# Kernel tuning notes

Measured on AMD Instinct MI355X. Metric: run time of the kernel, lower is better.

The kernel has to match this reference:

```python
"""Hybrid bidirectional encoder trunk, two layers, applied to two request batches with shared weights.

Layer 0 (even): macaron half SwiGLU -> [GQA (qk-RMSNorm, 2-D axial rotary) || MLA (low-rank q/kv, decoupled axial rotary key)]
                as parallel head groups behind one combined input projection and one output projection -> macaron half SwiGLU.
Layer 1 (odd):  macaron half SwiGLU -> multi-scale centred pooling mixer (windows 2/4/8/16) -> macaron half SwiGLU.
Every sub-layer uses sandwich RMSNorm (pre and post); the post-norm output is added to the residual (x1/2 for the FFN halves).

Inputs:  x_prompt (BATCH, SEQ, D_MODEL), x_sample (DEC_BATCH, DEC_SEQ, D_MODEL), per-layer weights.
Outputs: (y_prompt (BATCH, SEQ, D_MODEL), y_sample (DEC_BATCH, DEC_SEQ, D_MODEL)).
"""
import jax, jax.numpy as jnp
from jax import lax
import numpy as np

D_MODEL = 2048
BATCH = 2
SEQ = 8192
DEPTH = 2
DEC_BATCH = 4
DEC_SEQ = 8192

GRID_W = 64
Q_BLOCK = 128
D_FF = 5632
NORM_EPS = 1e-6
ROPE_BASE = 10000.0
A_HEADS = 8
A_KV_HEADS = 2
A_HEAD_DIM = 128
B_HEADS = 8
B_Q_LORA = 512
B_KV_LORA = 256
B_NOPE_DIM = 128
B_ROPE_DIM = 64
B_V_DIM = 128
POOL_WINDOWS = (2, 4, 8, 16)
POOL_GROUP = D_MODEL // 4
IN_SIZES = (A_HEADS * A_HEAD_DIM, A_KV_HEADS * A_HEAD_DIM, A_KV_HEADS * A_HEAD_DIM, B_Q_LORA, B_KV_LORA, B_ROPE_DIM)
IN_COLS = 1024 + 256 + 256 + 512 + 256 + 64
MIX_WIDTH = A_HEADS * A_HEAD_DIM + B_HEADS * B_V_DIM


def rms_norm(x, g):
    xf = x.astype(jnp.float32)
    y = xf * lax.rsqrt(jnp.mean(xf * xf, axis=-1, keepdims=True) + NORM_EPS)
    return (y * g.astype(jnp.float32)).astype(x.dtype)


def swiglu(x, w_gate, w_up, w_down):
    return (jax.nn.silu(x @ w_gate) * (x @ w_up)) @ w_down


def axial_rope_angles(seq_len, rot_dim):
    rows = seq_len // GRID_W
    row = jnp.repeat(jnp.arange(rows, dtype=jnp.float32), GRID_W)
    col = jnp.tile(jnp.arange(GRID_W, dtype=jnp.float32), rows)
    half = rot_dim // 2
    freqs = ROPE_BASE ** (-jnp.arange(0, half, 2, dtype=jnp.float32) / half)
    ang = jnp.concatenate([row[:, None] * freqs, col[:, None] * freqs], axis=-1)
    return jnp.cos(ang), jnp.sin(ang)


def apply_rope(x, cos, sin):
    xp = x.astype(jnp.float32).reshape(*x.shape[:-1], x.shape[-1] // 2, 2)
    x0, x1 = xp[..., 0], xp[..., 1]
    c = cos[None, :, None, :]
    s = sin[None, :, None, :]
    out = jnp.stack([x0 * c - x1 * s, x0 * s + x1 * c], axis=-1)
    return out.reshape(x.shape).astype(x.dtype)


def blocked_attention(q, k, v, scale):
    b, s, h, dq = q.shape
    hkv = k.shape[2]
    g = h // hkv
    dv = v.shape[-1]
    nb = s // Q_BLOCK
    qb = q.reshape(b, nb, Q_BLOCK, hkv, g, dq).transpose(1, 0, 2, 3, 4, 5)

    def one_block(qblk):
        sc = jnp.einsum('bqhgd,bkhd->bhgqk', qblk, k, preferred_element_type=jnp.float32) * scale
        p = jax.nn.softmax(sc, axis=-1).astype(v.dtype)
        return jnp.einsum('bhgqk,bkhe->bqhge', p, v)

    o = lax.map(one_block, qb)
    return o.transpose(1, 0, 2, 3, 4, 5).reshape(b, s, h * dv)


def parallel_attention_mixer(h, w_in, a_q_norm_g, a_k_norm_g, b_cq_norm_g, b_w_uq, b_ckv_norm_g, b_w_ukv, w_out, rope_a, rope_b):
    b, s, _ = h.shape
    offs = [int(v) for v in np.cumsum(IN_SIZES)[:-1]]
    qa, ka, va, cq, ckv, kr = jnp.split(h @ w_in, offs, axis=-1)
    cos_a, sin_a = rope_a
    qa = apply_rope(rms_norm(qa.reshape(b, s, A_HEADS, A_HEAD_DIM), a_q_norm_g), cos_a, sin_a)
    ka = apply_rope(rms_norm(ka.reshape(b, s, A_KV_HEADS, A_HEAD_DIM), a_k_norm_g), cos_a, sin_a)
    va = va.reshape(b, s, A_KV_HEADS, A_HEAD_DIM)
    oa = blocked_attention(qa, ka, va, A_HEAD_DIM ** -0.5)
    cos_b, sin_b = rope_b
    qb = (rms_norm(cq, b_cq_norm_g) @ b_w_uq).reshape(b, s, B_HEADS, B_NOPE_DIM + B_ROPE_DIM)
    q_nope, q_rope = qb[..., :B_NOPE_DIM], qb[..., B_NOPE_DIM:]
    q_rope = apply_rope(q_rope, cos_b, sin_b)
    kv = (rms_norm(ckv, b_ckv_norm_g) @ b_w_ukv).reshape(b, s, B_HEADS, B_NOPE_DIM + B_V_DIM)
    k_nope, vb = kv[..., :B_NOPE_DIM], kv[..., B_NOPE_DIM:]
    k_rope = apply_rope(kr[:, :, None, :], cos_b, sin_b)
    q_full = jnp.concatenate([q_nope, q_rope], axis=-1)
    k_full = jnp.concatenate([k_nope, jnp.broadcast_to(k_rope, (b, s, B_HEADS, B_ROPE_DIM))], axis=-1)
    ob = blocked_attention(q_full, k_full, vb, (B_NOPE_DIM + B_ROPE_DIM) ** -0.5)
    return jnp.concatenate([oa, ob], axis=-1) @ w_out


def multiscale_pool_mixer(h, pool_w, pool_scale):
    b, s, _ = h.shape
    t = jnp.arange(s)
    outs = []
    for gi, w in enumerate(POOL_WINDOWS):
        xf = h[..., gi * POOL_GROUP:(gi + 1) * POOL_GROUP].astype(jnp.float32)
        cs = jnp.concatenate([jnp.zeros((b, 1, POOL_GROUP), jnp.float32), jnp.cumsum(xf, axis=1)], axis=1)
        lo = jnp.clip(t - w // 2, 0, s)
        hi = jnp.clip(t + w // 2, 0, s)
        mean = (cs[:, hi] - cs[:, lo]) / (hi - lo).astype(jnp.float32)[None, :, None]
        pooled = (mean - xf).astype(h.dtype)
        outs.append(pooled @ pool_w[gi])
    return jnp.concatenate(outs, axis=-1) * pool_scale


def ffn_half(x, pre_g, w_gate, w_up, w_down, post_g):
    return x + 0.5 * rms_norm(swiglu(rms_norm(x, pre_g), w_gate, w_up, w_down), post_g)


def run_trunk(x, layers):
    s = x.shape[1]
    rope_a = axial_rope_angles(s, A_HEAD_DIM)
    rope_b = axial_rope_angles(s, B_ROPE_DIM)
    for i in range(DEPTH):
        p = layers[i]
        x = ffn_half(x, *p['ffn1'])
        pre_g, *mix_w, post_g = p['mix']
        hn = rms_norm(x, pre_g)
        if i % 2 == 0:
            m = parallel_attention_mixer(hn, *mix_w, rope_a, rope_b)
        else:
            m = multiscale_pool_mixer(hn, *mix_w)
        x = x + rms_norm(m, post_g)
        x = ffn_half(x, *p['ffn2'])
    return x


def setup_inputs(seed: int = 0) -> dict:
    key = jax.random.key(seed)
    ki = iter(jax.random.split(key, 64))

    def dense(shape, fan_in):
        return jax.random.normal(next(ki), shape, jnp.float32) * fan_in ** -0.5

    def gain(n):
        return 1.0 + 0.05 * jax.random.normal(next(ki), (n,), jnp.float32)

    def ffn(prefix):
        return {prefix + '_pre_g': gain(D_MODEL),
                prefix + '_w_gate': dense((D_MODEL, D_FF), D_MODEL),
                prefix + '_w_up': dense((D_MODEL, D_FF), D_MODEL),
                prefix + '_w_down': dense((D_FF, D_MODEL), D_FF),
                prefix + '_post_g': gain(D_MODEL)}

    d = {}
    d['x_prompt'] = jax.random.normal(next(ki), (BATCH, SEQ, D_MODEL), jnp.float32)
    d['x_sample'] = jax.random.normal(next(ki), (DEC_BATCH, DEC_SEQ, D_MODEL), jnp.float32)
    d.update(ffn('l0_ffn1'))
    d['l0_mix_pre_g'] = gain(D_MODEL)
    d['l0_w_in'] = dense((D_MODEL, IN_COLS), D_MODEL)
    d['l0_a_q_norm_g'] = gain(A_HEAD_DIM)
    d['l0_a_k_norm_g'] = gain(A_HEAD_DIM)
    d['l0_b_cq_norm_g'] = gain(B_Q_LORA)
    d['l0_b_w_uq'] = dense((B_Q_LORA, B_HEADS * (B_NOPE_DIM + B_ROPE_DIM)), B_Q_LORA)
    d['l0_b_ckv_norm_g'] = gain(B_KV_LORA)
    d['l0_b_w_ukv'] = dense((B_KV_LORA, B_HEADS * (B_NOPE_DIM + B_V_DIM)), B_KV_LORA)
    d['l0_w_out'] = dense((MIX_WIDTH, D_MODEL), MIX_WIDTH)
    d['l0_mix_post_g'] = gain(D_MODEL)
    d.update(ffn('l0_ffn2'))
    d.update(ffn('l1_ffn1'))
    d['l1_mix_pre_g'] = gain(D_MODEL)
    d['l1_pool_w'] = dense((len(POOL_WINDOWS), POOL_GROUP, POOL_GROUP), POOL_GROUP)
    d['l1_pool_scale'] = 1.0 + 0.1 * jax.random.normal(next(ki), (D_MODEL,), jnp.float32)
    d['l1_mix_post_g'] = gain(D_MODEL)
    d.update(ffn('l1_ffn2'))
    return d


def reference(x_prompt, x_sample,
              l0_ffn1_pre_g, l0_ffn1_w_gate, l0_ffn1_w_up, l0_ffn1_w_down, l0_ffn1_post_g,
              l0_mix_pre_g, l0_w_in, l0_a_q_norm_g, l0_a_k_norm_g, l0_b_cq_norm_g, l0_b_w_uq,
              l0_b_ckv_norm_g, l0_b_w_ukv, l0_w_out, l0_mix_post_g,
              l0_ffn2_pre_g, l0_ffn2_w_gate, l0_ffn2_w_up, l0_ffn2_w_down, l0_ffn2_post_g,
              l1_ffn1_pre_g, l1_ffn1_w_gate, l1_ffn1_w_up, l1_ffn1_w_down, l1_ffn1_post_g,
              l1_mix_pre_g, l1_pool_w, l1_pool_scale, l1_mix_post_g,
              l1_ffn2_pre_g, l1_ffn2_w_gate, l1_ffn2_w_up, l1_ffn2_w_down, l1_ffn2_post_g):
    layers = [
        {'ffn1': (l0_ffn1_pre_g, l0_ffn1_w_gate, l0_ffn1_w_up, l0_ffn1_w_down, l0_ffn1_post_g),
         'mix': (l0_mix_pre_g, l0_w_in, l0_a_q_norm_g, l0_a_k_norm_g, l0_b_cq_norm_g, l0_b_w_uq,
                 l0_b_ckv_norm_g, l0_b_w_ukv, l0_w_out, l0_mix_post_g),
         'ffn2': (l0_ffn2_pre_g, l0_ffn2_w_gate, l0_ffn2_w_up, l0_ffn2_w_down, l0_ffn2_post_g)},
        {'ffn1': (l1_ffn1_pre_g, l1_ffn1_w_gate, l1_ffn1_w_up, l1_ffn1_w_down, l1_ffn1_post_g),
         'mix': (l1_mix_pre_g, l1_pool_w, l1_pool_scale, l1_mix_post_g),
         'ffn2': (l1_ffn2_pre_g, l1_ffn2_w_gate, l1_ffn2_w_up, l1_ffn2_w_down, l1_ffn2_post_g)},
    ]
    y_prompt = run_trunk(x_prompt, layers)
    y_sample = run_trunk(x_sample, layers)
    return (y_prompt, y_sample)
```

## Files before the change

kernel.hip:

```cpp
#include <hip/hip_runtime.h>
#include <hip/hip_cooperative_groups.h>
#include <cstdio>
#include <cstdint>
namespace cg = cooperative_groups;

#define LAS __attribute__((address_space(3)))
typedef unsigned short bf16_t;
typedef short bf16x8 __attribute__((ext_vector_type(8)));
typedef short s16x4 __attribute__((ext_vector_type(4)));
typedef float f32x4 __attribute__((ext_vector_type(4)));
typedef float f32x16 __attribute__((ext_vector_type(16)));
typedef unsigned u32x4 __attribute__((ext_vector_type(4)));
typedef unsigned u32x2 __attribute__((ext_vector_type(2)));

constexpr int T = 49152, DM = 2048, DFF = 5632, SEQ = 8192, NPROMPT = 16384;
constexpr float EPS = 1e-6f;
constexpr size_t MiB = 1u << 20;
constexpr size_t FFN_W_BYTES = 66 * MiB, WGU_BYTES = 44 * MiB;
constexpr size_t WS_W3 = 1 * MiB;
constexpr size_t OUT_MIXW = 198 * MiB;
constexpr size_t OFF_WIN = 0, OFF_WUQ = 10 * MiB, OFF_WUKV = OFF_WUQ + 3 * MiB / 2, OFF_WOUT = OFF_WUKV + 1 * MiB, OFF_WPOOL = OFF_WOUT + 8 * MiB;
constexpr size_t WS_XN = 67 * MiB;
constexpr size_t WS_X16 = 259 * MiB;
constexpr size_t WS_H = 451 * MiB;
constexpr size_t WS_QQ = WS_H, WS_PB = WS_H + 288 * MiB, WS_MIX = WS_H + 288 * MiB, WS_POOL = WS_H;
constexpr size_t WS_END = 979 * MiB;
constexpr int LDQQ = 3072, LDPB = 1024;

__device__ __forceinline__ unsigned cvt_pk_bf16(float lo, float hi) { unsigned r; asm volatile("v_cvt_pk_bf16_f32 %0, %1, %2" : "=v"(r) : "v"(lo), "v"(hi)); return r; }
typedef float f32x2_t __attribute__((ext_vector_type(2))); typedef __bf16 bf16x2_t __attribute__((ext_vector_type(2)));
__device__ __forceinline__ unsigned cvt_pk_s(float lo, float hi) { f32x2_t v = {lo, hi}; bf16x2_t b = __builtin_convertvector(v, bf16x2_t); return __builtin_bit_cast(unsigned, b); }
__device__ __forceinline__ float bflo(unsigned w) { return __uint_as_float(w << 16); }
__device__ __forceinline__ float bfhi(unsigned w) { return __uint_as_float(w & 0xffff0000u); }
__device__ __forceinline__ int opaque_tid() { int t = threadIdx.x; asm volatile("" : "+v"(t)); return t; }
__device__ __forceinline__ float wave_sum(float v) {
#pragma unroll
    for (int o = 1; o < 64; o <<= 1) v += __shfl_xor(v, o);
    return v;
}

namespace pg8 {
constexpr int BM = 256, BK = 64, HALF = 128, HTB = HALF * BK * 2, STAGE_BYTES = 8 * HTB, NXCD = 8;
__host__ __device__ __forceinline__ int lds_byte(int r, int c) { const int st = (r >> 4) * 2 + (c >> 5), rr = r & 15, cc = c & 31, ob = rr * 64 + cc * 2; return st * 1024 + (ob ^ (((ob >> 9) & 1) << 5)); }
__host__ __device__ __forceinline__ void stage_rc(int b, int& R, int& C) { const int st = b / 1024, sb = b % 1024, swz = sb ^ (((sb >> 9) & 1) << 5); R = (st >> 1) * 16 + swz / 64; C = (st & 1) * 32 + (swz % 64) / 2; }
__host__ __device__ __forceinline__ int perm32(int rho) { const int n = rho >> 4, i = rho & 15; return 8 * (i >> 2) + 4 * n + (i & 3); }

struct Unit { int pm, pn; };
struct Gemm { const bf16_t* A; const bf16_t* Bt; int lda, ldb, M, N, K, agrp; };

struct StaticOrder {
    int nM, nN, nwg, G, c, WGM;
    __device__ void init(int M, int N, int G_, int c_, int wgm = 8) { nM = M / BM; nN = N / BM; nwg = nM * nN; G = G_; c = c_; WGM = wgm; }
    __device__ bool next(int i, Unit& u) const {
        const long L = (long)i * G + c; if (L >= nwg) return false;
        int wgid = (int)L; { const int q = nwg / NXCD, r = nwg % NXCD, xcd = wgid % NXCD, off = wgid / NXCD; wgid = (xcd < r ? xcd * (q + 1) : r * (q + 1) + (xcd - r) * q) + off; }
        const int nig = WGM * nN, gid = wgid / nig, fm = gid * WGM, gsz = (nM - fm) < WGM ? (nM - fm) : WGM;
        u.pm = fm + ((wgid % nig) % gsz); u.pn = (wgid % nig) / gsz; return true;
    }
};

struct EpiBf16 {
    static constexpr bool PERM = true;
    bf16_t* O; int ldc; int coloff; int mode; bf16_t* O2; int ldc2;
    __device__ __forceinline__ void operator()(const f32x4 (&acc)[2][2][4][2], const Unit& u, int wr, int wc, int fr, int fq) const {
        const int row0 = u.pm * BM + wr * 64 + fr; int colt = u.pn * BM + coloff; bf16_t* base = O; int ld = ldc;
        if (mode == 1) { if (u.pn < 4) colt = u.pn * 256; else if (u.pn < 6) colt = 2560 + (u.pn - 4) * 256; else { base = O2; ld = ldc2; colt = (u.pn - 6) * 256; } }
        const int col0 = colt + wc * 32 + 8 * fq;
#pragma unroll
        for (int ai = 0; ai < 2; ++ai)
#pragma unroll
            for (int m = 0; m < 4; ++m) { bf16_t* rowp = base + (size_t)(row0 + ai * HALF + m * 16) * ld + col0;
#pragma unroll
                for (int bj = 0; bj < 2; ++bj) { const f32x4 v0 = acc[ai][bj][m][0], v1 = acc[ai][bj][m][1];
                    u32x4 w; w.x = cvt_pk_s(v0[0], v0[1]); w.y = cvt_pk_s(v0[2], v0[3]); w.z = cvt_pk_s(v1[0], v1[1]); w.w = cvt_pk_s(v1[2], v1[3]);
                    *(u32x4*)(rowp + bj * HALF) = w; } }
    }
};
__device__ __forceinline__ float silu_mul(float g, float u) { return g * __builtin_amdgcn_rcpf(1.0f + __builtin_amdgcn_exp2f(-1.4426950408889634f * g)) * u; }
struct EpiSwiGLU {
    static constexpr bool PERM = true;
    bf16_t* O; int ldc;
    __device__ __forceinline__ void operator()(const f32x4 (&acc)[2][2][4][2], const Unit& u, int wr, int wc, int fr, int fq) const {
        const int row0 = u.pm * BM + wr * 64 + fr; const int col0 = u.pn * HALF + wc * 32 + 8 * fq;
#pragma unroll
        for (int ai = 0; ai < 2; ++ai)
#pragma unroll
            for (int m = 0; m < 4; ++m) { bf16_t* rowp = O + (size_t)(row0 + ai * HALF + m * 16) * ldc + col0;
                const f32x4 g0 = acc[ai][0][m][0], g1 = acc[ai][0][m][1], u0 = acc[ai][1][m][0], u1 = acc[ai][1][m][1];
                const f32x4 a0 = g0 * -1.4426950408889634f, a1 = g1 * -1.4426950408889634f;
                f32x4 e0, e1;
                e0[0] = __builtin_amdgcn_exp2f(a0[0]); e0[1] = __builtin_amdgcn_exp2f(a0[1]); e0[2] = __builtin_amdgcn_exp2f(a0[2]); e0[3] = __builtin_amdgcn_exp2f(a0[3]);
                e1[0] = __builtin_amdgcn_exp2f(a1[0]); e1[1] = __builtin_amdgcn_exp2f(a1[1]); e1[2] = __builtin_amdgcn_exp2f(a1[2]); e1[3] = __builtin_amdgcn_exp2f(a1[3]);
                const f32x4 d0 = e0 + 1.0f, d1 = e1 + 1.0f; const f32x4 t0 = g0 * u0, t1 = g1 * u1;
                f32x4 r0, r1;
                r0[0] = __builtin_amdgcn_rcpf(d0[0]); r0[1] = __builtin_amdgcn_rcpf(d0[1]); r0[2] = __builtin_amdgcn_rcpf(d0[2]); r0[3] = __builtin_amdgcn_rcpf(d0[3]);
                r1[0] = __builtin_amdgcn_rcpf(d1[0]); r1[1] = __builtin_amdgcn_rcpf(d1[1]); r1[2] = __builtin_amdgcn_rcpf(d1[2]); r1[3] = __builtin_amdgcn_rcpf(d1[3]);
// ... 308 lines not shown
            if (og + 1u == (tg + 1u) * nx) xb_add(&bar[XB_TOPGEN], 1u);
            else XB_SPIN(xb_ld(&bar[XB_TOPGEN]) == tg, bar);
            __builtin_amdgcn_fence(__ATOMIC_ACQUIRE, "agent");
            xb_add(&bar[XB_XGEN(x)], 1u);
            asm volatile("s_waitcnt vmcnt(0)" ::: "memory");
        } else {
            XB_SPIN(xb_ld(&bar[XB_XGEN(x)]) == gen, bar);
            __builtin_amdgcn_fence(__ATOMIC_ACQUIRE, "agent");
            asm volatile("s_waitcnt vmcnt(0)" ::: "memory");
        }
    }
    __syncthreads();
}

struct Params { const float* in[36]; float* out; unsigned char* ws; long ph_lo, ph_hi; };
constexpr int LDS_BYTES = 163840;

__device__ __forceinline__ int transpose_dst(int mode, int n0) {
    if (mode == 1) return (n0 >> 7) * 256 + (n0 & 127);
    if (mode == 2) return (n0 >> 7) * 256 + 128 + (n0 & 127);
    if (mode == 3) { const int h = n0 / 192, d0 = n0 % 192; return d0 < 128 ? h * 128 + d0 : 1024 + h * 64 + (d0 - 128); }
    return n0;
}
__device__ __forceinline__ void transpose_matrix(const float* W, int K, int N, bf16_t* WT, int ldt, int mode, int gw, int NGW, int lane, float wscale = 1.0f) {
    constexpr int NI = 4;
    const int nblk = N / 32, nitems = (K / 64) * nblk; const int kg = lane >> 3, nq = lane & 7;
    for (int it0 = gw; it0 < nitems; it0 += NGW * NI) {
        f32x4 v[NI][8];
#pragma unroll
        for (int q = 0; q < NI; ++q) { const int it = it0 + q * NGW; if (it < nitems) { const int kb = it / nblk, nb = it % nblk;
#pragma unroll
            for (int i = 0; i < 8; ++i) v[q][i] = *(const f32x4*)(W + (size_t)(64 * kb + 8 * kg + i) * N + 32 * nb + 4 * nq); } }
#pragma unroll
        for (int q = 0; q < NI; ++q) { const int it = it0 + q * NGW; if (it < nitems) { const int kb = it / nblk, nb = it % nblk, dst = transpose_dst(mode, 32 * nb);
#pragma unroll
            for (int c = 0; c < 4; ++c) { u32x4 o; o.x = cvt_pk_bf16(v[q][0][c] * wscale, v[q][1][c] * wscale); o.y = cvt_pk_bf16(v[q][2][c] * wscale, v[q][3][c] * wscale); o.z = cvt_pk_bf16(v[q][4][c] * wscale, v[q][5][c] * wscale); o.w = cvt_pk_bf16(v[q][6][c] * wscale, v[q][7][c] * wscale);
                *(u32x4*)(WT + (size_t)(dst + 4 * nq + c) * ldt + 64 * kb + 8 * kg) = o; } } }
    }
}
__device__ __forceinline__ const float* xin_row(const Params& p, int r) { return r < NPROMPT ? p.in[0] + (size_t)r * DM : p.in[1] + (size_t)(r - NPROMPT) * DM; }

__device__ __forceinline__ void prenorm_rows(const Params& p, const float* g, bf16_t* XN, int gw, int NGW, int lane) {
    f32x4 gg[8];
#pragma unroll
    for (int j = 0; j < 4; ++j) { gg[2 * j] = *(const f32x4*)(g + j * 512 + lane * 8); gg[2 * j + 1] = *(const f32x4*)(g + j * 512 + lane * 8 + 4); }
    for (int r0 = gw; r0 < T; r0 += 2 * NGW) {
        int rr[2]; rr[0] = r0; rr[1] = (r0 + NGW < T) ? r0 + NGW : r0;
        f32x4 v[2][8];
#pragma unroll
        for (int k = 0; k < 2; ++k) { const float* xr = xin_row(p, rr[k]);
#pragma unroll
            for (int j = 0; j < 4; ++j) { v[k][2 * j] = *(const f32x4*)(xr + j * 512 + lane * 8); v[k][2 * j + 1] = *(const f32x4*)(xr + j * 512 + lane * 8 + 4); } }
#pragma unroll
        for (int k = 0; k < 2; ++k) { float ss = 0.f;
#pragma unroll
            for (int j = 0; j < 8; ++j) ss += (v[k][j].x * v[k][j].x + v[k][j].y * v[k][j].y) + (v[k][j].z * v[k][j].z + v[k][j].w * v[k][j].w);
            const float rstd = rsqrtf(wave_sum(ss) * (1.f / DM) + EPS);
#pragma unroll
            for (int j = 0; j < 4; ++j) { const f32x4 a = v[k][2 * j] * rstd * gg[2 * j], b = v[k][2 * j + 1] * rstd * gg[2 * j + 1];
// ... 1 lines not shown
                *(u32x4*)(XN + (size_t)rr[k] * DM + j * 512 + lane * 8) = w; } }
    }
}
__device__ __forceinline__ f32x4 ylo(const u32x4 w) { return (f32x4){bflo(w.x), bfhi(w.x), bflo(w.y), bfhi(w.y)}; }
__device__ __forceinline__ f32x4 yhi(const u32x4 w) { return (f32x4){bflo(w.z), bfhi(w.z), bflo(w.w), bfhi(w.w)}; }
__device__ __forceinline__ float sq4(const f32x4 t) { return (t.x * t.x + t.y * t.y) + (t.z * t.z + t.w * t.w); }
__device__ __forceinline__ void resid_rows(const Params& p, const bf16_t* Y, const float* cs, const float* post_g, float alpha, bool first, const float* next_g, bf16_t* XN, bf16_t* X16,
                                           int gw, int NGW, int lane) {
    const bool last = (next_g == nullptr);
    f32x4 pg[8], ng[8];
#pragma unroll
    for (int j = 0; j < 4; ++j) { pg[2 * j] = *(const f32x4*)(post_g + j * 512 + lane * 8); pg[2 * j + 1] = *(const f32x4*)(post_g + j * 512 + lane * 8 + 4); }
    if (cs) {
#pragma unroll
        for (int j = 0; j < 4; ++j) { pg[2 * j] *= *(const f32x4*)(cs + j * 512 + lane * 8); pg[2 * j + 1] *= *(const f32x4*)(cs + j * 512 + lane * 8 + 4); }
    }
    if (next_g) {
#pragma unroll
        for (int j = 0; j < 4; ++j) { ng[2 * j] = *(const f32x4*)(next_g + j * 512 + lane * 8); ng[2 * j + 1] = *(const f32x4*)(next_g + j * 512 + lane * 8 + 4); }
    }
    for (int r = gw; r < T; r += NGW) {
        u32x4 yw[4]; f32x4 xv[8];
#pragma unroll
        for (int j = 0; j < 4; ++j) yw[j] = __builtin_nontemporal_load((const u32x4*)(Y + (size_t)r * DM + j * 512 + lane * 8));
        if (first) { const float* xr = xin_row(p, r);
#pragma unroll
            for (int j = 0; j < 4; ++j) { xv[2 * j] = *(const f32x4*)(xr + j * 512 + lane * 8); xv[2 * j + 1] = *(const f32x4*)(xr + j * 512 + lane * 8 + 4); }
        } else { u32x4 xw[4];
#pragma unroll
            for (int j = 0; j < 4; ++j) xw[j] = __builtin_nontemporal_load((const u32x4*)(X16 + (size_t)r * DM + j * 512 + lane * 8));
#pragma unroll
            for (int j = 0; j < 4; ++j) { xv[2 * j] = ylo(xw[j]); xv[2 * j + 1] = yhi(xw[j]); }
        }
        float ss = 0.f;
        if (cs) {
#pragma unroll
            for (int j = 0; j < 4; ++j) ss += sq4(ylo(yw[j]) * *(const f32x4*)(cs + j * 512 + lane * 8)) + sq4(yhi(yw[j]) * *(const f32x4*)(cs + j * 512 + lane * 8 + 4));
        } else {
#pragma unroll
            for (int j = 0; j < 4; ++j) ss += sq4(ylo(yw[j])) + sq4(yhi(yw[j]));
        }
        const float rs = alpha * rsqrtf(wave_sum(ss) * (1.f / DM) + EPS); float ss2 = 0.f;
#pragma unroll
        for (int j = 0; j < 4; ++j) { xv[2 * j] += (ylo(yw[j]) * rs) * pg[2 * j]; xv[2 * j + 1] += (yhi(yw[j]) * rs) * pg[2 * j + 1]; ss2 += sq4(xv[2 * j]) + sq4(xv[2 * j + 1]); }
        if (last) { float* xo = p.out + (size_t)r * DM;
#pragma unroll
            for (int j = 0; j < 4; ++j) { __builtin_nontemporal_store(xv[2 * j], (f32x4*)(xo + j * 512 + lane * 8)); __builtin_nontemporal_store(xv[2 * j + 1], (f32x4*)(xo + j * 512 + lane * 8 + 4)); }
        } else {
#pragma unroll
            for (int j = 0; j < 4; ++j) { const f32x4 a = xv[2 * j], b = xv[2 * j + 1];
                u32x4 w; w.x = cvt_pk_bf16(a.x, a.y); w.y = cvt_pk_bf16(a.z, a.w); w.z = cvt_pk_bf16(b.x, b.y); w.w = cvt_pk_bf16(b.z, b.w);
                *(u32x4*)(X16 + (size_t)r * DM + j * 512 + lane * 8) = w; }
            const float r2 = rsqrtf(wave_sum(ss2) * (1.f / DM) + EPS);
#pragma unroll
            for (int j = 0; j < 4; ++j) { const f32x4 a = (xv[2 * j] * r2) * ng[2 * j], b = (xv[2 * j + 1] * r2) * ng[2 * j + 1];
                u32x4 w; w.x = cvt_pk_bf16(a.x, a.y); w.y = cvt_pk_bf16(a.z, a.w); w.z = cvt_pk_bf16(b.x, b.y); w.w = cvt_pk_bf16(b.z, b.w);
                *(u32x4*)(XN + (size_t)r * DM + j * 512 + lane * 8) = w; }
        }
    }
}
__device__ __forceinline__ void rope_cs(float ang, float& c, float& s) {
    float rev = ang * 0.15915494309189535f; rev -= rintf(rev);
    c = __builtin_amdgcn_cosf(rev); s = __builtin_amdgcn_sinf(rev);
}
__device__ __forceinline__ void qknorm_rows(const Params& p, bf16_t* QQ, bf16_t* PB, int gw, int NGW, int lane) {
    const float* gq = p.in[9]; const float* gk = p.in[10]; const float* gcq = p.in[11]; const float* gckv = p.in[13];
    const float gq0 = gq[2 * lane], gq1 = gq[2 * lane + 1], gk0 = gk[2 * lane], gk1 = gk[2 * lane + 1];
    float gc[12];
#pragma unroll
    for (int j = 0; j < 4; ++j) { gc[2 * j] = gcq[j * 128 + 2 * lane]; gc[2 * j + 1] = gcq[j * 128 + 2 * lane + 1]; }
#pragma unroll
    for (int j = 0; j < 2; ++j) { gc[8 + 2 * j] = gckv[j * 128 + 2 * lane]; gc[9 + 2 * j] = gckv[j * 128 + 2 * lane + 1]; }
    const float fA = __builtin_amdgcn_exp2f(-(float)(lane & 31) * (13.287712379549449f / 32.f));
    const float fB = __builtin_amdgcn_exp2f(-(float)(lane & 15) * (13.287712379549449f / 16.f));
    for (int r = gw; r < T; r += NGW) {
        const int s = r & (SEQ - 1), ri = s >> 6, ci = s & 63;
        bf16_t* q = QQ + (size_t)r * LDQQ; bf16_t* pb = PB + (size_t)r * LDPB;
        unsigned wq[10], wp[6], wk = 0u;
#pragma unroll
        for (int h = 0; h < 10; ++h) wq[h] = *(const unsigned*)(q + (h < 8 ? h * 128 : 2560 + (h - 8) * 128) + 2 * lane);
#pragma unroll
        for (int j = 0; j < 6; ++j) wp[j] = *(const unsigned*)(pb + j * 128 + 2 * lane);
        if (lane < 32) wk = *(const unsigned*)(pb + 768 + 2 * lane);
        float cA, sA, cB, sB; rope_cs((float)(lane < 32 ? ri : ci) * fA, cA, sA); rope_cs((float)((lane & 31) < 16 ? ri : ci) * fB, cB, sB);
        unsigned oq[10], op[6];
#pragma unroll
        for (int h = 0; h < 10; ++h) {
            float a = bflo(wq[h]), b = bfhi(wq[h]);
            const float rstd = rsqrtf(wave_sum(a * a + b * b) * (1.f / 128.f) + EPS);
            a = a * rstd * (h < 8 ? gq0 : gk0); b = b * rstd * (h < 8 ? gq1 : gk1);
            const float qs = h < 8 ? 0.12751743f : 1.0f;
            oq[h] = cvt_pk_bf16((a * cA - b * sA) * qs, (a * sA + b * cA) * qs);
        }
        { float ss = 0.f;
#pragma unroll
          for (int j = 0; j < 4; ++j) ss += bflo(wp[j]) * bflo(wp[j]) + bfhi(wp[j]) * bfhi(wp[j]);
          const float rstd = rsqrtf(wave_sum(ss) * (1.f / 512.f) + EPS);
#pragma unroll
          for (int j = 0; j < 4; ++j) op[j] = cvt_pk_bf16(bflo(wp[j]) * rstd * gc[2 * j], bfhi(wp[j]) * rstd * gc[2 * j + 1]); }
        { float ss = 0.f;
#pragma unroll
          for (int j = 4; j < 6; ++j) ss += bflo(wp[j]) * bflo(wp[j]) + bfhi(wp[j]) * bfhi(wp[j]);
          const float rstd = rsqrtf(wave_sum(ss) * (1.f / 256.f) + EPS);
#pragma unroll
          for (int j = 4; j < 6; ++j) op[j] = cvt_pk_bf16(bflo(wp[j]) * rstd * gc[2 * j], bfhi(wp[j]) * rstd * gc[2 * j + 1]); }
#pragma unroll
        for (int h = 0; h < 10; ++h) *(unsigned*)(q + (h < 8 ? h * 128 : 2560 + (h - 8) * 128) + 2 * lane) = oq[h];
#pragma unroll
        for (int j = 0; j < 6; ++j) *(unsigned*)(pb + j * 128 + 2 * lane) = op[j];
        if (lane < 32) { const float a = bflo(wk), b = bfhi(wk); *(unsigned*)(pb + 768 + 2 * lane) = cvt_pk_bf16(a * cB - b * sB, a * sB + b * cB); }
    }
}
__device__ __forceinline__ void qrope_rows(bf16_t* QQ, int gw, int NGW, int lane) {
    const float fB = __builtin_amdgcn_exp2f(-(float)(lane & 15) * (13.287712379549449f / 16.f));
    for (int r0 = gw; r0 < T; r0 += 2 * NGW) {
        unsigned w[2][4]; const int r1 = r0 + NGW;
#pragma unroll
        for (int j = 0; j < 4; ++j) { w[0][j] = *(const unsigned*)(QQ + (size_t)r0 * LDQQ + 2048 + j * 128 + 2 * lane); if (r1 < T) w[1][j] = *(const unsigned*)(QQ + (size_t)r1 * LDQQ + 2048 + j * 128 + 2 * lane); }
#pragma unroll
        for (int k = 0; k < 2; ++k) { const int r = k ? r1 : r0; if (r < T) {
            const int s = r & (SEQ - 1), ri = s >> 6, ci = s & 63;
            float cB, sB; rope_cs((float)((lane & 31) < 16 ? ri : ci) * fB, cB, sB);
#pragma unroll
            for (int j = 0; j < 4; ++j) { const float a = bflo(w[k][j]), b = bfhi(w[k][j]);
                *(unsigned*)(QQ + (size_t)r * LDQQ + 2048 + j * 128 + 2 * lane) = cvt_pk_bf16(a * cB - b * sB, a * sB + b * cB); } } }
    }
}
template <int J> __device__ __forceinline__ void pool_group(const bf16_t* XN, bf16_t* POOL, int r, int s, size_t base, int lane) {
    constexpr int hw = 1 << J, W = 2 * hw;
    const int lo = (s - hw) < 0 ? 0 : (s - hw), hi = (s + hw) > SEQ ? SEQ : (s + hw);
    u32x4 w[W];
#pragma unroll
    for (int i = 0; i < W; ++i) { int t = s - hw + i; t = t < 0 ? 0 : (t >= SEQ ? SEQ - 1 : t); w[i] = *(const u32x4*)(XN + (base + t) * DM + J * 512 + lane * 8); }
// ... 13 lines not shown
        pool_group<0>(XN, POOL, r, s, base, lane); pool_group<1>(XN, POOL, r, s, base, lane); pool_group<2>(XN, POOL, r, s, base, lane); pool_group<3>(XN, POOL, r, s, base, lane);
    }
}

#ifndef NDUP
#define NDUP 0
#define DUP_LIST {0}
#endif
__device__ __forceinline__ int slot_phase(int s) { constexpr int d[NDUP + 1] = DUP_LIST; int ph = s;
#pragma unroll
    for (int i = 0; i < NDUP; ++i) ph -= (s > d[i] + i) ? 1 : 0;
    return ph; }
enum { K_PRO = 0, K_GU, K_PLAIN, K_RESID, K_QKN, K_QROPE, K_ATT, K_POOL };
constexpr int NPHASE = 23;

__global__ void __launch_bounds__(512) mega_fwd(Params p) {
    extern __shared__ __attribute__((aligned(16))) unsigned char lds[];
    cg::grid_group grid = cg::this_grid();
    volatile LAS unsigned* xst = (volatile LAS unsigned*)((LAS unsigned char*)lds + LDS_BYTES - 64);
    if (threadIdx.x == 0) { xst[0] = 0u; xst[1] = 0u; (void)xb_add(&((unsigned*)p.ws)[XB_XCNT(xb_xcc_id())], 1u); }
    __syncthreads();
    for (int slot = (int)p.ph_lo; slot < (int)p.ph_hi; ++slot) {
        const int ph = slot_phase(slot);
        int G = gridDim.x, bx = blockIdx.x; asm volatile("" : "+s"(G), "+s"(bx));
        const int NGW = G * 8;
        size_t zoff = 0; asm volatile("" : "+s"(zoff));
        unsigned char* ws = p.ws + zoff;
        bf16_t* XN = (bf16_t*)(ws + WS_XN); bf16_t* Hb = (bf16_t*)(ws + WS_H); bf16_t* QQ = (bf16_t*)(ws + WS_QQ); bf16_t* PB = (bf16_t*)(ws + WS_PB);
        bf16_t* MIX = (bf16_t*)(ws + WS_MIX); bf16_t* POOL = (bf16_t*)(ws + WS_POOL); bf16_t* KVb = XN;
        unsigned char* ob = (unsigned char*)p.out + zoff;
        unsigned char* mixw = ob + OUT_MIXW;
        bf16_t* Win_t = (bf16_t*)(mixw + OFF_WIN); bf16_t* Wuq_t = (bf16_t*)(mixw + OFF_WUQ); bf16_t* Wukv_t = (bf16_t*)(mixw + OFF_WUKV); bf16_t* Wout_t = (bf16_t*)(mixw + OFF_WOUT); bf16_t* Wpool_t = (bf16_t*)(mixw + OFF_WPOOL);
        bf16_t* X16 = (bf16_t*)(ws + WS_X16);
        int kind = K_PRO, fs = 0, ngemm = 1;
        const int tid = opaque_tid(), lane = tid & 63, wave = __builtin_amdgcn_readfirstlane(tid >> 6), gw = bx * 8 + wave;
        if (ph == 0) kind = K_PRO;
        else if (ph == 1 || ph == 11 || ph == 14 || ph == 20) { kind = K_GU; fs = ph == 1 ? 0 : ph == 11 ? 1 : ph == 14 ? 2 : 3; }
        else if (ph == 2 || ph == 12 || ph == 15 || ph == 21) { kind = K_PLAIN; fs = ph == 2 ? 0 : ph == 12 ? 1 : ph == 15 ? 2 : 3; }
        else if (ph == 3 || ph == 13 || ph == 16 || ph == 22 || ph == 10 || ph == 19) kind = K_RESID;
        else if (ph == 4 || ph == 9 || ph == 18) kind = K_PLAIN;
        else if (ph == 6) { kind = K_PLAIN; ngemm = 2; }
        else if (ph == 5) kind = K_QKN;
        else if (ph == 7) kind = K_QROPE;
        else if (ph == 8) kind = K_ATT;
        else if (ph == 17) kind = K_POOL;

        if (kind == K_PRO) {
            for (int s = 0; s < 4; ++s) {
                const int b = s == 0 ? 2 : s == 1 ? 17 : s == 2 ? 22 : 31;
                unsigned char* wb = s < 3 ? ob + (size_t)s * FFN_W_BYTES : ws + WS_W3; bf16_t* Wgu = (bf16_t*)wb; bf16_t* Wd = (bf16_t*)(wb + WGU_BYTES);
                transpose_matrix(p.in[b + 1], DM, DFF, Wgu, DM, 1, gw, NGW, lane);
                transpose_matrix(p.in[b + 2], DM, DFF, Wgu, DM, 2, gw, NGW, lane);
                transpose_matrix(p.in[b + 3], DFF, DM, Wd, DFF, 0, gw, NGW, lane);
            }
            transpose_matrix(p.in[8], DM, 2368, Win_t, DM, 0, gw, NGW, lane);
            for (int i = gw * 64 + lane; i < (2560 - 2368) * DM / 8; i += NGW * 64) *(u32x4*)(Win_t + (size_t)2368 * DM + (size_t)i * 8) = (u32x4){0u, 0u, 0u, 0u};
            transpose_matrix(p.in[12], 512, 1536, Wuq_t, 512, 3, gw, NGW, lane, 0.10411755f);
            transpose_matrix(p.in[14], 256, 2048, Wukv_t, 256, 0, gw, NGW, lane);
            transpose_matrix(p.in[15], 2048, 2048, Wout_t, 2048, 0, gw, NGW, lane);
            for (int gi = 0; gi < 4; ++gi) transpose_matrix(p.in[28] + (size_t)gi * 512 * 512, 512, 512, Wpool_t + (size_t)gi * 512 * 512, 512, 0, gw, NGW, lane);
            prenorm_rows(p, p.in[2], XN, gw, NGW, lane);
        } else if (kind == K_GU) {
            bf16_t* Wgu = (bf16_t*)(fs < 3 ? ob + (size_t)fs * FFN_W_BYTES : ws + WS_W3);
            pg8::Gemm g{XN, Wgu, DM, DM, T, 2 * DFF, DM, 0}; pg8::StaticOrder S; S.init(T, 2 * DFF, G, bx);
            pg8::EpiSwiGLU E{Hb, DFF};
            pg8::gemm_phase<pg8::EpiSwiGLU>((LAS unsigned char*)lds, g, S, E);
        } else if (kind == K_PLAIN) {
            for (int q = 0; q < ngemm; ++q) {
                pg8::Gemm g; pg8::EpiBf16 E{nullptr, 0, 0, 0, nullptr, 0};
                if (ph == 4) { g = pg8::Gemm{XN, Win_t, DM, DM, T, 2560, DM, 0}; E = pg8::EpiBf16{QQ, LDQQ, 0, 1, PB, LDPB}; }
                else if (ph == 6 && q == 0) { g = pg8::Gemm{PB, Wuq_t, LDPB, 512, T, 1536, 512, 0}; E = pg8::EpiBf16{QQ, LDQQ, 1024, 0, nullptr, 0}; }
                else if (ph == 6) { g = pg8::Gemm{PB + 512, Wukv_t, LDPB, 256, T, 2048, 256, 0}; E = pg8::EpiBf16{KVb, DM, 0, 0, nullptr, 0}; }
                else if (ph == 9) { g = pg8::Gemm{QQ, Wout_t, LDQQ, DM, T, DM, DM, 0}; E = pg8::EpiBf16{MIX, DM, 0, 0, nullptr, 0}; }
                else if (ph == 18) { g = pg8::Gemm{POOL, Wpool_t, DM, 512, T, DM, 512, 2}; E = pg8::EpiBf16{MIX, DM, 0, 0, nullptr, 0}; }
                else { bf16_t* Wd = (bf16_t*)((fs < 3 ? ob + (size_t)fs * FFN_W_BYTES : ws + WS_W3) + WGU_BYTES); g = pg8::Gemm{Hb, Wd, DFF, DFF, T, DM, DFF, 0}; E = pg8::EpiBf16{XN, DM, 0, 0, nullptr, 0}; }
                pg8::StaticOrder S; S.init(T, g.N, G, bx, (g.N == DM) ? 4 : 8);
                pg8::gemm_phase<pg8::EpiBf16>((LAS unsigned char*)lds, g, S, E);
            }
        } else if (kind == K_RESID) {
            const bf16_t* Y; const float* cs = nullptr; const float* post; const float* next; float alpha = 0.5f; bool first = false;
            if (ph == 3) { Y = XN; post = p.in[6]; next = p.in[7]; first = true; }
            else if (ph == 10) { Y = MIX; post = p.in[16]; next = p.in[17]; alpha = 1.f; }
            else if (ph == 13) { Y = XN; post = p.in[21]; next = p.in[22]; }
            else if (ph == 16) { Y = XN; post = p.in[26]; next = p.in[27]; }
            else if (ph == 19) { Y = MIX; cs = p.in[29]; post = p.in[30]; next = p.in[31]; alpha = 1.f; }
            else { Y = XN; post = p.in[35]; next = nullptr; }
            resid_rows(p, Y, cs, post, alpha, first, next, XN, X16, gw, NGW, lane);
        } else if (kind == K_QKN) {
            qknorm_rows(p, QQ, PB, gw, NGW, lane);
        } else if (kind == K_QROPE) {
            qrope_rows(QQ, gw, NGW, lane);
        } else if (kind == K_ATT) {
            for (int u = bx; u < 3072; u += G) {
                const int mla = u / 1536, v = u % 1536, grp = v >> 8, w = v & 255, bh = grp * 8 + (w & 7), qb = w >> 3, b = bh >> 3, h = bh & 7;
                const size_t row0 = (size_t)b * SEQ, q0 = row0 + (size_t)qb * 256;
                if (!mla) {
                    att::attn_unit<false>(QQ + q0 * LDQQ + h * 128, nullptr, QQ + row0 * LDQQ + 2560 + (h >> 2) * 128, nullptr, QQ + row0 * LDQQ + 2816 + (h >> 2) * 128,
                                          QQ + q0 * LDQQ + h * 128, (char*)lds, (LAS unsigned char*)lds);
                } else {
                    att::attn_unit<true>(QQ + q0 * LDQQ + 1024 + h * 128, QQ + q0 * LDQQ + 2048 + h * 64, KVb + row0 * DM + h * 256, PB + row0 * LDPB + 768, KVb + row0 * DM + h * 256 + 128,
                                         QQ + q0 * LDQQ + 1024 + h * 128, (char*)lds, (LAS unsigned char*)lds);
                }
            }
        } else if (kind == K_POOL) {
            pool_rows(XN, POOL, gw, NGW, lane);
        }
        if (slot + 1 < (int)p.ph_hi) { if (slot == 0) grid.sync(); else xcd_barrier((unsigned*)ws, xst); }
    }
// ... 25 lines not shown
```

Before: 16.16 ms.

## Fuse MLA query rope into GEMM epilogue, fold pool scale into weights, vectorize qk-norm

```diff
diff --git a/kernel.hip b/kernel.hip
--- a/kernel.hip
+++ b/kernel.hip
@@ -39,6 +39,11 @@
     return v;
 }
 
+__device__ __forceinline__ void rope_cs(float ang, float& c, float& s) {
+    float rev = ang * 0.15915494309189535f; rev -= rintf(rev);
+    c = __builtin_amdgcn_cosf(rev); s = __builtin_amdgcn_sinf(rev);
+}
+
 namespace pg8 {
 constexpr int BM = 256, BK = 64, HALF = 128, HTB = HALF * BK * 2, STAGE_BYTES = 8 * HTB, NXCD = 8;
 __host__ __device__ __forceinline__ int lds_byte(int r, int c) { const int st = (r >> 4) * 2 + (c >> 5), rr = r & 15, cc = c & 31, ob = rr * 64 + cc * 2; return st * 1024 + (ob ^ (((ob >> 9) & 1) << 5)); }
@@ -66,12 +71,26 @@
         const int row0 = u.pm * BM + wr * 64 + fr; int colt = u.pn * BM + coloff; bf16_t* base = O; int ld = ldc;
         if (mode == 1) { if (u.pn < 4) colt = u.pn * 256; else if (u.pn < 6) colt = 2560 + (u.pn - 4) * 256; else { base = O2; ld = ldc2; colt = (u.pn - 6) * 256; } }
         const int col0 = colt + wc * 32 + 8 * fq;
+        const bool rope = (mode == 2) && (u.pn >= 4);
+        float rf[2][4];
+#pragma unroll
+        for (int bj = 0; bj < 2; ++bj)
+#pragma unroll
+            for (int k = 0; k < 4; ++k) rf[bj][k] = __builtin_amdgcn_exp2f(-(float)(((((bj * HALF + wc * 32 + 8 * fq) & 63) >> 1) & 15) + k) * (13.287712379549449f / 16.f));
 #pragma unroll
         for (int ai = 0; ai < 2; ++ai)
 #pragma unroll
             for (int m = 0; m < 4; ++m) { bf16_t* rowp = base + (size_t)(row0 + ai * HALF + m * 16) * ld + col0;
 #pragma unroll
-                for (int bj = 0; bj < 2; ++bj) { const f32x4 v0 = acc[ai][bj][m][0], v1 = acc[ai][bj][m][1];
+                for (int bj = 0; bj < 2; ++bj) { f32x4 v0 = acc[ai][bj][m][0], v1 = acc[ai][bj][m][1];
+                    if (rope) {
+                        const int sq = (row0 + ai * HALF + m * 16) & 8191; const int cl = (u.pn - 4) * BM + bj * HALF + wc * 32 + 8 * fq, i0 = (cl & 63) >> 1;
+                        const float pos = (float)(i0 < 16 ? (sq >> 6) : (sq & 63));
+                        float c_, s_;
+                        rope_cs(pos * rf[bj][0], c_, s_); { const float a = v0[0], b = v0[1]; v0[0] = a * c_ - b * s_; v0[1] = a * s_ + b * c_; }
+                        rope_cs(pos * rf[bj][1], c_, s_); { const float a = v0[2], b = v0[3]; v0[2] = a * c_ - b * s_; v0[3] = a * s_ + b * c_; }
+                        rope_cs(pos * rf[bj][2], c_, s_); { const float a = v1[0], b = v1[1]; v1[0] = a * c_ - b * s_; v1[1] = a * s_ + b * c_; }
+                        rope_cs(pos * rf[bj][3], c_, s_); { const float a = v1[2], b = v1[3]; v1[2] = a * c_ - b * s_; v1[3] = a * s_ + b * c_; } }
                     u32x4 w; w.x = cvt_pk_s(v0[0], v0[1]); w.y = cvt_pk_s(v0[2], v0[3]); w.z = cvt_pk_s(v1[0], v1[1]); w.w = cvt_pk_s(v1[2], v1[3]);
                     *(u32x4*)(rowp + bj * HALF) = w; } }
     }
@@ -426,7 +445,7 @@
     if (mode == 3) { const int h = n0 / 192, d0 = n0 % 192; return d0 < 128 ? h * 128 + d0 : 1024 + h * 64 + (d0 - 128); }
     return n0;
 }
-__device__ __forceinline__ void transpose_matrix(const float* W, int K, int N, bf16_t* WT, int ldt, int mode, int gw, int NGW, int lane, float wscale = 1.0f) {
+__device__ __forceinline__ void transpose_matrix(const float* W, int K, int N, bf16_t* WT, int ldt, int mode, int gw, int NGW, int lane, float wscale = 1.0f, const float* nscale = nullptr) {
     constexpr int NI = 4;
     const int nblk = N / 32, nitems = (K / 64) * nblk; const int kg = lane >> 3, nq = lane & 7;
     for (int it0 = gw; it0 < nitems; it0 += NGW * NI) {
@@ -437,8 +456,9 @@
             for (int i = 0; i < 8; ++i) v[q][i] = *(const f32x4*)(W + (size_t)(64 * kb + 8 * kg + i) * N + 32 * nb + 4 * nq); } }
 #pragma unroll
         for (int q = 0; q < NI; ++q) { const int it = it0 + q * NGW; if (it < nitems) { const int kb = it / nblk, nb = it % nblk, dst = transpose_dst(mode, 32 * nb);
-#pragma unroll
-            for (int c = 0; c < 4; ++c) { u32x4 o; o.x = cvt_pk_bf16(v[q][0][c] * wscale, v[q][1][c] * wscale); o.y = cvt_pk_bf16(v[q][2][c] * wscale, v[q][3][c] * wscale); o.z = cvt_pk_bf16(v[q][4][c] * wscale, v[q][5][c] * wscale); o.w = cvt_pk_bf16(v[q][6][c] * wscale, v[q][7][c] * wscale);
+            f32x4 ns = {wscale, wscale, wscale, wscale}; if (nscale) ns = *(const f32x4*)(nscale + 32 * nb + 4 * nq) * wscale;
+#pragma unroll
+            for (int c = 0; c < 4; ++c) { const float ws_ = ns[c]; u32x4 o; o.x = cvt_pk_bf16(v[q][0][c] * ws_, v[q][1][c] * ws_); o.y = cvt_pk_bf16(v[q][2][c] * ws_, v[q][3][c] * ws_); o.z = cvt_pk_bf16(v[q][4][c] * ws_, v[q][5][c] * ws_); o.w = cvt_pk_bf16(v[q][6][c] * ws_, v[q][7][c] * ws_);
                 *(u32x4*)(WT + (size_t)(dst + 4 * nq + c) * ldt + 64 * kb + 8 * kg) = o; } } }
     }
 }
@@ -486,13 +506,13 @@
     for (int r = gw; r < T; r += NGW) {
         u32x4 yw[4]; f32x4 xv[8];
 #pragma unroll
-        for (int j = 0; j < 4; ++j) yw[j] = __builtin_nontemporal_load((const u32x4*)(Y + (size_t)r * DM + j * 512 + lane * 8));
+        for (int j = 0; j < 4; ++j) yw[j] = *(const u32x4*)(Y + (size_t)r * DM + j * 512 + lane * 8);
         if (first) { const float* xr = xin_row(p, r);
 #pragma unroll
             for (int j = 0; j < 4; ++j) { xv[2 * j] = *(const f32x4*)(xr + j * 512 + lane * 8); xv[2 * j + 1] = *(const f32x4*)(xr + j * 512 + lane * 8 + 4); }
         } else { u32x4 xw[4];
 #pragma unroll
-            for (int j = 0; j < 4; ++j) xw[j] = __builtin_nontemporal_load((const u32x4*)(X16 + (size_t)r * DM + j * 512 + lane * 8));
+            for (int j = 0; j < 4; ++j) xw[j] = *(const u32x4*)(X16 + (size_t)r * DM + j * 512 + lane * 8);
 #pragma unroll
             for (int j = 0; j < 4; ++j) { xv[2 * j] = ylo(xw[j]); xv[2 * j + 1] = yhi(xw[j]); }
         }
@@ -509,7 +529,7 @@
         for (int j = 0; j < 4; ++j) { xv[2 * j] += (ylo(yw[j]) * rs) * pg[2 * j]; xv[2 * j + 1] += (yhi(yw[j]) * rs) * pg[2 * j + 1]; ss2 += sq4(xv[2 * j]) + sq4(xv[2 * j + 1]); }
         if (last) { float* xo = p.out + (size_t)r * DM;
 #pragma unroll
-            for (int j = 0; j < 4; ++j) { __builtin_nontemporal_store(xv[2 * j], (f32x4*)(xo + j * 512 + lane * 8)); __builtin_nontemporal_store(xv[2 * j + 1], (f32x4*)(xo + j * 512 + lane * 8 + 4)); }
+            for (int j = 0; j < 4; ++j) { *(f32x4*)(xo + j * 512 + lane * 8) = xv[2 * j]; *(f32x4*)(xo + j * 512 + lane * 8 + 4) = xv[2 * j + 1]; }
         } else {
 #pragma unroll
             for (int j = 0; j < 4; ++j) { const f32x4 a = xv[2 * j], b = xv[2 * j + 1];
@@ -523,56 +543,54 @@
         }
     }
 }
-__device__ __forceinline__ void rope_cs(float ang, float& c, float& s) {
-    float rev = ang * 0.15915494309189535f; rev -= rintf(rev);
-    c = __builtin_amdgcn_cosf(rev); s = __builtin_amdgcn_sinf(rev);
+__device__ __forceinline__ void unpack8(const u32x4 w, float (&x)[8]) { x[0] = bflo(w.x); x[1] = bfhi(w.x); x[2] = bflo(w.y); x[3] = bfhi(w.y); x[4] = bflo(w.z); x[5] = bfhi(w.z); x[6] = bflo(w.w); x[7] = bfhi(w.w); }
+__device__ __forceinline__ float sumsq8(const float (&x)[8]) { return ((x[0] * x[0] + x[1] * x[1]) + (x[2] * x[2] + x[3] * x[3])) + ((x[4] * x[4] + x[5] * x[5]) + (x[6] * x[6] + x[7] * x[7])); }
+__device__ __forceinline__ float sum16(float v) { v += __shfl_xor(v, 1); v += __shfl_xor(v, 2); v += __shfl_xor(v, 4); v += __shfl_xor(v, 8); return v; }
+__device__ __forceinline__ u32x4 norm_rope8(const float (&x)[8], float rs, const float (&g)[8], const float (&c)[4], const float (&sn)[4], float qs) {
+    unsigned o[4];
+#pragma unroll
+    for (int k = 0; k < 4; ++k) { const float a = x[2 * k] * rs * g[2 * k], b = x[2 * k + 1] * rs * g[2 * k + 1]; o[k] = cvt_pk_bf16((a * c[k] - b * sn[k]) * qs, (a * sn[k] + b * c[k]) * qs); }
+    return (u32x4){o[0], o[1], o[2], o[3]};
 }
 __device__ __forceinline__ void qknorm_rows(const Params& p, bf16_t* QQ, bf16_t* PB, int gw, int NGW, int lane) {
-    const float* gq = p.in[9]; const float* gk = p.in[10]; const float* gcq = p.in[11]; const float* gckv = p.in[13];
-    const float gq0 = gq[2 * lane], gq1 = gq[2 * lane + 1], gk0 = gk[2 * lane], gk1 = gk[2 * lane + 1];
-    float gc[12];
-#pragma unroll
-    for (int j = 0; j < 4; ++j) { gc[2 * j] = gcq[j * 128 + 2 * lane]; gc[2 * j + 1] = gcq[j * 128 + 2 * lane + 1]; }
-#pragma unroll
-    for (int j = 0; j < 2; ++j) { gc[8 + 2 * j] = gckv[j * 128 + 2 * lane]; gc[9 + 2 * j] = gckv[j * 128 + 2 * lane + 1]; }
-    const float fA = __builtin_amdgcn_exp2f(-(float)(lane & 31) * (13.287712379549449f / 32.f));
-    const float fB = __builtin_amdgcn_exp2f(-(float)(lane & 15) * (13.287712379549449f / 16.f));
+    const int c = lane & 15;
+    float gq[8], gk[8], gcq[8], gckv[8], fa[4], fb[4];
+#pragma unroll
+    for (int i = 0; i < 8; ++i) { gq[i] = p.in[9][8 * c + i]; gk[i] = p.in[10][8 * c + i]; gcq[i] = p.in[11][8 * lane + i]; gckv[i] = p.in[13][8 * (lane & 31) + i]; }
+#pragma unroll
+    for (int k = 0; k < 4; ++k) { fa[k] = __builtin_amdgcn_exp2f(-(float)(4 * (c & 7) + k) * (13.287712379549449f / 32.f)); fb[k] = __builtin_amdgcn_exp2f(-(float)(4 * (lane & 3) + k) * (13.287712379549449f / 16.f)); }
     for (int r = gw; r < T; r += NGW) {
         const int s = r & (SEQ - 1), ri = s >> 6, ci = s & 63;
         bf16_t* q = QQ + (size_t)r * LDQQ; bf16_t* pb = PB + (size_t)r * LDPB;
-        unsigned wq[10], wp[6], wk = 0u;
-#pragma unroll
-        for (int h = 0; h < 10; ++h) wq[h] = *(const unsigned*)(q + (h < 8 ? h * 128 : 2560 + (h - 8) * 128) + 2 * lane);
-#pragma unroll
-        for (int j = 0; j < 6; ++j) wp[j] = *(const unsigned*)(pb + j * 128 + 2 * lane);
-        if (lane < 32) wk = *(const unsigned*)(pb + 768 + 2 * lane);
-        float cA, sA, cB, sB; rope_cs((float)(lane < 32 ? ri : ci) * fA, cA, sA); rope_cs((float)((lane & 31) < 16 ? ri : ci) * fB, cB, sB);
-        unsigned oq[10], op[6];
-#pragma unroll
-        for (int h = 0; h < 10; ++h) {
-            float a = bflo(wq[h]), b = bfhi(wq[h]);
-            const float rstd = rsqrtf(wave_sum(a * a + b * b) * (1.f / 128.f) + EPS);
-            a = a * rstd * (h < 8 ? gq0 : gk0); b = b * rstd * (h < 8 ? gq1 : gk1);
-            const float qs = h < 8 ? 0.12751743f : 1.0f;
-            oq[h] = cvt_pk_bf16((a * cA - b * sA) * qs, (a * sA + b * cA) * qs);
-        }
-        { float ss = 0.f;
-#pragma unroll
-          for (int j = 0; j < 4; ++j) ss += bflo(wp[j]) * bflo(wp[j]) + bfhi(wp[j]) * bfhi(wp[j]);
-          const float rstd = rsqrtf(wave_sum(ss) * (1.f / 512.f) + EPS);
-#pragma unroll
-          for (int j = 0; j < 4; ++j) op[j] = cvt_pk_bf16(bflo(wp[j]) * rstd * gc[2 * j], bfhi(wp[j]) * rstd * gc[2 * j + 1]); }
-        { float ss = 0.f;
-#pragma unroll
-          for (int j = 4; j < 6; ++j) ss += bflo(wp[j]) * bflo(wp[j]) + bfhi(wp[j]) * bfhi(wp[j]);
-          const float rstd = rsqrtf(wave_sum(ss) * (1.f / 256.f) + EPS);
-#pragma unroll
-          for (int j = 4; j < 6; ++j) op[j] = cvt_pk_bf16(bflo(wp[j]) * rstd * gc[2 * j], bfhi(wp[j]) * rstd * gc[2 * j + 1]); }
-#pragma unroll
-        for (int h = 0; h < 10; ++h) *(unsigned*)(q + (h < 8 ? h * 128 : 2560 + (h - 8) * 128) + 2 * lane) = oq[h];
-#pragma unroll
-        for (int j = 0; j < 6; ++j) *(unsigned*)(pb + j * 128 + 2 * lane) = op[j];
-        if (lane < 32) { const float a = bflo(wk), b = bfhi(wk); *(unsigned*)(pb + 768 + 2 * lane) = cvt_pk_bf16(a * cB - b * sB, a * sB + b * cB); }
+        const u32x4 z4 = {0u, 0u, 0u, 0u};
+        const u32x4 wqa = *(const u32x4*)(q + lane * 8), wqb = *(const u32x4*)(q + 512 + lane * 8);
+        const u32x4 wk = lane < 32 ? *(const u32x4*)(q + 2560 + lane * 8) : z4;
+        const u32x4 wcq = *(const u32x4*)(pb + lane * 8);
+        const u32x4 wckv = lane < 32 ? *(const u32x4*)(pb + 512 + lane * 8) : z4;
+        const u32x4 wkr = lane < 8 ? *(const u32x4*)(pb + 768 + lane * 8) : z4;
+        float cA[4], sA[4], cB[4], sB[4];
+        { const float posA = (float)(c < 8 ? ri : ci), posB = (float)((lane & 7) < 4 ? ri : ci);
+#pragma unroll
+          for (int k = 0; k < 4; ++k) { rope_cs(posA * fa[k], cA[k], sA[k]); rope_cs(posB * fb[k], cB[k], sB[k]); } }
+        float xa[8], xb[8], xk[8], xc[8], xv[8], xr[8];
+        unpack8(wqa, xa); unpack8(wqb, xb); unpack8(wk, xk); unpack8(wcq, xc); unpack8(wckv, xv); unpack8(wkr, xr);
+        const float rsa = rsqrtf(sum16(sumsq8(xa)) * (1.f / 128.f) + EPS), rsb = rsqrtf(sum16(sumsq8(xb)) * (1.f / 128.f) + EPS), rsk = rsqrtf(sum16(sumsq8(xk)) * (1.f / 128.f) + EPS);
+        const float rsc = rsqrtf(wave_sum(sumsq8(xc)) * (1.f / 512.f) + EPS), rsv = rsqrtf(wave_sum(sumsq8(xv)) * (1.f / 256.f) + EPS);
+        const u32x4 oqa = norm_rope8(xa, rsa, gq, cA, sA, 0.12751743f), oqb = norm_rope8(xb, rsb, gq, cA, sA, 0.12751743f);
+        const u32x4 ok = norm_rope8(xk, rsk, gk, cA, sA, 1.0f);
+        u32x4 ocq, ockv, okr;
+        ocq.x = cvt_pk_bf16(xc[0] * rsc * gcq[0], xc[1] * rsc * gcq[1]); ocq.y = cvt_pk_bf16(xc[2] * rsc * gcq[2], xc[3] * rsc * gcq[3]);
+        ocq.z = cvt_pk_bf16(xc[4] * rsc * gcq[4], xc[5] * rsc * gcq[5]); ocq.w = cvt_pk_bf16(xc[6] * rsc * gcq[6], xc[7] * rsc * gcq[7]);
+        ockv.x = cvt_pk_bf16(xv[0] * rsv * gckv[0], xv[1] * rsv * gckv[1]); ockv.y = cvt_pk_bf16(xv[2] * rsv * gckv[2], xv[3] * rsv * gckv[3]);
+        ockv.z = cvt_pk_bf16(xv[4] * rsv * gckv[4], xv[5] * rsv * gckv[5]); ockv.w = cvt_pk_bf16(xv[6] * rsv * gckv[6], xv[7] * rsv * gckv[7]);
+        { unsigned o[4];
+#pragma unroll
+          for (int k = 0; k < 4; ++k) { const float a = xr[2 * k], b = xr[2 * k + 1]; o[k] = cvt_pk_bf16(a * cB[k] - b * sB[k], a * sB[k] + b * cB[k]); }
+          okr = (u32x4){o[0], o[1], o[2], o[3]}; }
+        *(u32x4*)(q + lane * 8) = oqa; *(u32x4*)(q + 512 + lane * 8) = oqb;
+        if (lane < 32) { *(u32x4*)(q + 2560 + lane * 8) = ok; *(u32x4*)(pb + 512 + lane * 8) = ockv; }
+        *(u32x4*)(pb + lane * 8) = ocq;
+        if (lane < 8) *(u32x4*)(pb + 768 + lane * 8) = okr;
     }
 }
 __device__ __forceinline__ void qrope_rows(bf16_t* QQ, int gw, int NGW, int lane) {
@@ -632,6 +650,7 @@
     __syncthreads();
     for (int slot = (int)p.ph_lo; slot < (int)p.ph_hi; ++slot) {
         const int ph = slot_phase(slot);
+        if (ph == 7) continue;
         int G = gridDim.x, bx = blockIdx.x; asm volatile("" : "+s"(G), "+s"(bx));
         const int NGW = G * 8;
         size_t zoff = 0; asm volatile("" : "+s"(zoff));
@@ -668,7 +687,7 @@
             transpose_matrix(p.in[12], 512, 1536, Wuq_t, 512, 3, gw, NGW, lane, 0.10411755f);
             transpose_matrix(p.in[14], 256, 2048, Wukv_t, 256, 0, gw, NGW, lane);
             transpose_matrix(p.in[15], 2048, 2048, Wout_t, 2048, 0, gw, NGW, lane);
-            for (int gi = 0; gi < 4; ++gi) transpose_matrix(p.in[28] + (size_t)gi * 512 * 512, 512, 512, Wpool_t + (size_t)gi * 512 * 512, 512, 0, gw, NGW, lane);
+            for (int gi = 0; gi < 4; ++gi) transpose_matrix(p.in[28] + (size_t)gi * 512 * 512, 512, 512, Wpool_t + (size_t)gi * 512 * 512, 512, 0, gw, NGW, lane, 1.0f, p.in[29] + gi * 512);
             prenorm_rows(p, p.in[2], XN, gw, NGW, lane);
         } else if (kind == K_GU) {
             bf16_t* Wgu = (bf16_t*)(fs < 3 ? ob + (size_t)fs * FFN_W_BYTES : ws + WS_W3);
@@ -679,7 +698,7 @@
             for (int q = 0; q < ngemm; ++q) {
                 pg8::Gemm g; pg8::EpiBf16 E{nullptr, 0, 0, 0, nullptr, 0};
                 if (ph == 4) { g = pg8::Gemm{XN, Win_t, DM, DM, T, 2560, DM, 0}; E = pg8::EpiBf16{QQ, LDQQ, 0, 1, PB, LDPB}; }
-                else if (ph == 6 && q == 0) { g = pg8::Gemm{PB, Wuq_t, LDPB, 512, T, 1536, 512, 0}; E = pg8::EpiBf16{QQ, LDQQ, 1024, 0, nullptr, 0}; }
+                else if (ph == 6 && q == 0) { g = pg8::Gemm{PB, Wuq_t, LDPB, 512, T, 1536, 512, 0}; E = pg8::EpiBf16{QQ, LDQQ, 1024, 2, nullptr, 0}; }
                 else if (ph == 6) { g = pg8::Gemm{PB + 512, Wukv_t, LDPB, 256, T, 2048, 256, 0}; E = pg8::EpiBf16{KVb, DM, 0, 0, nullptr, 0}; }
                 else if (ph == 9) { g = pg8::Gemm{QQ, Wout_t, LDQQ, DM, T, DM, DM, 0}; E = pg8::EpiBf16{MIX, DM, 0, 0, nullptr, 0}; }
                 else if (ph == 18) { g = pg8::Gemm{POOL, Wpool_t, DM, 512, T, DM, 512, 2}; E = pg8::EpiBf16{MIX, DM, 0, 0, nullptr, 0}; }
@@ -693,7 +712,7 @@
             else if (ph == 10) { Y = MIX; post = p.in[16]; next = p.in[17]; alpha = 1.f; }
             else if (ph == 13) { Y = XN; post = p.in[21]; next = p.in[22]; }
             else if (ph == 16) { Y = XN; post = p.in[26]; next = p.in[27]; }
-            else if (ph == 19) { Y = MIX; cs = p.in[29]; post = p.in[30]; next = p.in[31]; alpha = 1.f; }
+            else if (ph == 19) { Y = MIX; post = p.in[30]; next = p.in[31]; alpha = 1.f; }
             else { Y = XN; post = p.in[35]; next = nullptr; }
             resid_rows(p, Y, cs, post, alpha, first, next, XN, X16, gw, NGW, lane);
         } else if (kind == K_QKN) {
```

Result: no change. 16.05 ms (-0.7%).
